# Performance work log

Measured on AMD Instinct MI355X. Metric: run time of the kernel, lower is better.

## Reference

```python
"""One inference step of a 2-layer hybrid diffusion / flow-matching backbone.

Layer pattern (interleaved, M = 2 token mixers, each widened with a SiLU gate
path Mamba-block style, so each layer is a single adaLN-modulated sub-layer):
  layer 0: Fourier token mixer (FNet-style real 2-D DFT over (positions, group channels),
           4 channel groups), gated, output projection
  layer 1: windowed grouped-query attention (+-128 tokens) with learned per-head sink
           logit, QK-norm, 2-D axial rotary on latent tokens, gated, output projection

Context (un-noised prefix, modulated by c_ctx) reads only context; latent tokens read
their latent neighbourhood plus all context keys in one softmax (attention layer);
the Fourier mixer treats context and latent as two separate sequences.

Inputs:
  x_prompt   (BATCH, SEQ, D_MODEL)              context tokens of new requests
  x_sample   (DEC_BATCH, DEC_SEQ, D_MODEL)      noisy latent tokens (grid, GRID_W wide)
  cache_k_l1 (DEC_BATCH, PAST_LEN, N_KV_HEADS, HEAD_DIM)  cached context keys, layer 1
  cache_v_l1 (DEC_BATCH, PAST_LEN, N_KV_HEADS, HEAD_DIM)  cached context values, layer 1
  c          (DEC_BATCH, D_MODEL)               conditioning vector of latent requests
  c_ctx      (D_MODEL,)                         learned conditioning vector for context
  + per-layer weights.
Output tuple:
  (y_prompt (BATCH, SEQ, D_MODEL),
   y_sample (DEC_BATCH, DEC_SEQ, D_MODEL),
   new_k_l1 (BATCH, SEQ, N_KV_HEADS, HEAD_DIM),
   new_v_l1 (BATCH, SEQ, N_KV_HEADS, HEAD_DIM))
"""
import jax, jax.numpy as jnp
from jax import lax

D_MODEL = 1024
BATCH = 16
SEQ = 256
DEPTH = 2
DEC_BATCH = 2
DEC_SEQ = 1024
PAST_LEN = 256

GRID_W = 64
N_MIXERS = 2
BRANCH_WIDTH = D_MODEL
N_FOURIER_GROUPS = 4
HEAD_DIM = 64
N_HEADS = BRANCH_WIDTH // HEAD_DIM
N_KV_HEADS = 4
GQA_GROUP = N_HEADS // N_KV_HEADS
KV_WIDTH = N_KV_HEADS * HEAD_DIM
WINDOW = 128
BLOCK = 128
ROPE_THETA = 10000.0
EPS = 1e-6
NEG_INF = -1e30


def rms_norm(x, w):
    xf = x.astype(jnp.float32)
    y = xf * lax.rsqrt(jnp.mean(xf * xf, axis=-1, keepdims=True) + EPS)
    return (y * w.astype(jnp.float32)).astype(x.dtype)


def modulation(cond, w_mod, b_mod):
    m = jax.nn.silu(cond) @ w_mod + b_mod
    shift, scale, gate = jnp.split(m[:, None, :], 3, axis=-1)
    return shift, scale, gate


def modulated_norm(x, cond, norm_w, w_mod, b_mod):
    shift, scale, gate = modulation(cond, w_mod, b_mod)
    return rms_norm(x, norm_w) * (1 + scale) + shift, gate


def fourier_mix(u):
    b, s, e = u.shape
    ug = u.astype(jnp.float32).reshape(b, s, N_FOURIER_GROUPS, e // N_FOURIER_GROUPS)
    f = jnp.fft.fft2(ug, axes=(1, 3), norm="ortho")
    return jnp.real(f).reshape(b, s, e).astype(u.dtype)


def fourier_layer(x, cond, norm_w, w_mod, b_mod, w_in, w_out):
    h, gate = modulated_norm(x, cond, norm_w, w_mod, b_mod)
    u, z = jnp.split(h @ w_in, 2, axis=-1)
    y = fourier_mix(u) * jax.nn.silu(z)
    return x + gate * (y @ w_out)


def attn_project(h, w_in, q_norm_w, k_norm_w):
    b, s, _ = h.shape
    q, k, v, z = jnp.split(h @ w_in, [BRANCH_WIDTH, BRANCH_WIDTH + KV_WIDTH,
                                      BRANCH_WIDTH + 2 * KV_WIDTH], axis=-1)
    q = rms_norm(q.reshape(b, s, N_KV_HEADS, GQA_GROUP, HEAD_DIM), q_norm_w)
    k = rms_norm(k.reshape(b, s, N_KV_HEADS, HEAD_DIM), k_norm_w)
    v = v.reshape(b, s, N_KV_HEADS, HEAD_DIM)
    return q, k, v, z


def axial_rope_tables(s):
    rows = s // GRID_W
    row = jnp.repeat(jnp.arange(rows, dtype=jnp.float32), GRID_W)
    col = jnp.tile(jnp.arange(GRID_W, dtype=jnp.float32), rows)
    n_freq = HEAD_DIM // 4
    inv = ROPE_THETA ** (-jnp.arange(n_freq, dtype=jnp.float32) / n_freq)
    ang = jnp.concatenate([row[:, None] * inv, col[:, None] * inv], axis=-1)
    return jnp.cos(ang), jnp.sin(ang)


def apply_rope(x, cos, sin):
    shp = (cos.shape[0],) + (1,) * (x.ndim - 3) + (cos.shape[1],)
    c, s_ = cos.reshape(shp), sin.reshape(shp)
    xf = x.astype(jnp.float32)
    x1, x2 = jnp.split(xf, 2, axis=-1)
    return jnp.concatenate([x1 * c - x2 * s_, x1 * s_ + x2 * c], axis=-1).astype(x.dtype)


def sink_softmax(scores, sink):
    s_col = jnp.broadcast_to(sink.astype(jnp.float32).reshape(N_KV_HEADS, GQA_GROUP, 1, 1),
                             scores.shape[:-1] + (1,))
    p = jax.nn.softmax(jnp.concatenate([scores, s_col], axis=-1), axis=-1)
    return p[..., :-1]


def context_attention(q, k, v, sink):
    b, s = q.shape[:2]
    nq = s // BLOCK
    scale = HEAD_DIM ** -0.5
    qb = jnp.moveaxis(q.reshape(b, nq, BLOCK, N_KV_HEADS, GQA_GROUP, HEAD_DIM), 1, 0)
    kf, vf = k.astype(jnp.float32), v.astype(jnp.float32)

    def one_block(qi):
        sc = jnp.einsum("bqkgd,bjkd->bkgqj", qi.astype(jnp.float32), kf) * scale
        p = sink_softmax(sc, sink)
        return jnp.einsum("bkgqj,bjkd->bqkgd", p, vf)

    o = lax.map(one_block, qb)
    return jnp.moveaxis(o, 0, 1).reshape(b, s, BRANCH_WIDTH).astype(q.dtype)


def latent_attention(q, k, v, k_ctx, v_ctx, sink):
    b, s = q.shape[:2]
    nb = s // BLOCK
    scale = HEAD_DIM ** -0.5
    pad = ((0, 0), (BLOCK, BLOCK), (0, 0), (0, 0))
    kp = jnp.pad(k.astype(jnp.float32), pad).reshape(b, nb + 2, BLOCK, N_KV_HEADS, HEAD_DIM)
    vp = jnp.pad(v.astype(jnp.float32), pad).reshape(b, nb + 2, BLOCK, N_KV_HEADS, HEAD_DIM)
    kb = jnp.concatenate([kp[:, :-2], kp[:, 1:-1], kp[:, 2:]], axis=2)
    vb = jnp.concatenate([vp[:, :-2], vp[:, 1:-1], vp[:, 2:]], axis=2)
    qb = q.astype(jnp.float32).reshape(b, nb, BLOCK, N_KV_HEADS, GQA_GROUP, HEAD_DIM)
    kc, vc = k_ctx.astype(jnp.float32), v_ctx.astype(jnp.float32)

    s_loc = jnp.einsum("bnqkgd,bnjkd->bnkgqj", qb, kb) * scale
    n_i = jnp.arange(nb)[:, None, None]
    q_i = jnp.arange(BLOCK)[None, :, None]
    k_j = jnp.arange(3 * BLOCK)[None, None, :]
    kpos = n_i * BLOCK + k_j - BLOCK
    qpos = n_i * BLOCK + q_i
    valid = (jnp.abs(kpos - qpos) <= WINDOW) & (kpos >= 0) & (kpos < s)
    s_loc = jnp.where(valid[None, :, None, None], s_loc, NEG_INF)
    s_ctx = jnp.einsum("bnqkgd,bjkd->bnkgqj", qb, kc) * scale

    p = sink_softmax(jnp.concatenate([s_loc, s_ctx], axis=-1), sink)
    p_loc, p_ctx = p[..., :3 * BLOCK], p[..., 3 * BLOCK:]
    o = (jnp.einsum("bnkgqj,bnjkd->bnqkgd", p_loc, vb)
         + jnp.einsum("bnkgqj,bjkd->bnqkgd", p_ctx, vc))
    return o.reshape(b, s, BRANCH_WIDTH).astype(q.dtype)


def attn_layer_context(x, cond, norm_w, w_mod, b_mod, w_in, q_norm_w, k_norm_w, sink, w_out):
    h, gate = modulated_norm(x, cond, norm_w, w_mod, b_mod)
    q, k, v, z = attn_project(h, w_in, q_norm_w, k_norm_w)
    o = context_attention(q, k, v, sink)
    return x + gate * ((o * jax.nn.silu(z)) @ w_out), k, v


def attn_layer_latent(x, cond, k_ctx, v_ctx, norm_w, w_mod, b_mod, w_in, q_norm_w, k_norm_w,
                      sink, w_out):
    h, gate = modulated_norm(x, cond, norm_w, w_mod, b_mod)
    q, k, v, z = attn_project(h, w_in, q_norm_w, k_norm_w)
    cos, sin = axial_rope_tables(x.shape[1])
    q, k = apply_rope(q, cos, sin), apply_rope(k, cos, sin)
    o = latent_attention(q, k, v, k_ctx, v_ctx, sink)
    return x + gate * ((o * jax.nn.silu(z)) @ w_out)


def setup_inputs(seed: int = 0) -> dict:
    key = jax.random.key(seed)
    ks = jax.random.split(key, 24)
    f32 = jnp.float32
    D, E = D_MODEL, BRANCH_WIDTH
    nrm = lambda k, shape, s: jax.random.normal(k, shape, f32) * s
    return {
        "x_prompt": nrm(ks[0], (BATCH, SEQ, D), 1.0),
        "x_sample": nrm(ks[1], (DEC_BATCH, DEC_SEQ, D), 1.0),
        "cache_k_l1": nrm(ks[2], (DEC_BATCH, PAST_LEN, N_KV_HEADS, HEAD_DIM), 1.0),
        "cache_v_l1": nrm(ks[3], (DEC_BATCH, PAST_LEN, N_KV_HEADS, HEAD_DIM), 1.0),
        "c": nrm(ks[4], (DEC_BATCH, D), 1.0),
        "c_ctx": nrm(ks[5], (D,), 1.0),
        "norm_w_l0": 1.0 + nrm(ks[6], (D,), 0.02),
        "w_mod_l0": nrm(ks[7], (D, 3 * D), 0.5 * D ** -0.5),
        "b_mod_l0": nrm(ks[8], (3 * D,), 0.02),
        "w_in_l0": nrm(ks[9], (D, 2 * E), D ** -0.5),
        "w_out_l0": nrm(ks[10], (E, D), E ** -0.5),
        "norm_w_l1": 1.0 + nrm(ks[11], (D,), 0.02),
        "w_mod_l1": nrm(ks[12], (D, 3 * D), 0.5 * D ** -0.5),
        "b_mod_l1": nrm(ks[13], (3 * D,), 0.02),
        "w_in_l1": nrm(ks[14], (D, 2 * E + 2 * KV_WIDTH), D ** -0.5),
        "q_norm_w_l1": 1.0 + nrm(ks[15], (HEAD_DIM,), 0.02),
        "k_norm_w_l1": 1.0 + nrm(ks[16], (HEAD_DIM,), 0.02),
        "sink_l1": nrm(ks[17], (N_HEADS,), 0.5),
        "w_out_l1": nrm(ks[18], (E, D), E ** -0.5),
    }


def reference(x_prompt, x_sample, cache_k_l1, cache_v_l1, c, c_ctx,
              norm_w_l0, w_mod_l0, b_mod_l0, w_in_l0, w_out_l0,
              norm_w_l1, w_mod_l1, b_mod_l1, w_in_l1, q_norm_w_l1, k_norm_w_l1, sink_l1,
              w_out_l1):
    fourier_params = (norm_w_l0, w_mod_l0, b_mod_l0, w_in_l0, w_out_l0)
    attn_params = (norm_w_l1, w_mod_l1, b_mod_l1, w_in_l1, q_norm_w_l1, k_norm_w_l1, sink_l1,
                   w_out_l1)
    layer_params = (fourier_params, attn_params)
    cond_ctx = c_ctx[None, :]
    xp, xs = x_prompt, x_sample
    new_k_l1, new_v_l1 = None, None
    for i in range(DEPTH):
        p = layer_params[i]
        if i % N_MIXERS == 0:
            xp = fourier_layer(xp, cond_ctx, *p)
            xs = fourier_layer(xs, c, *p)
        else:
            xp, new_k_l1, new_v_l1 = attn_layer_context(xp, cond_ctx, *p)
            xs = attn_layer_latent(xs, c, cache_k_l1, cache_v_l1, *p)
    return (xp, xs, new_k_l1, new_v_l1)
```

## Files before the change

kernel.hip:

```cpp
#include <hip/hip_runtime.h>
#include <hip/hip_cooperative_groups.h>
#include <stdint.h>
#include <cstdio>
namespace cg = cooperative_groups;

#ifndef SINGLE_LAUNCH
#define SINGLE_LAUNCH 1
#endif

typedef unsigned short bf16_t;
typedef short bf16x8 __attribute__((ext_vector_type(8)));
typedef float f32x16 __attribute__((ext_vector_type(16)));
typedef float f32x4 __attribute__((ext_vector_type(4)));
typedef unsigned u32x4 __attribute__((ext_vector_type(4)));
typedef unsigned u32x2 __attribute__((ext_vector_type(2)));
#define DEVI __device__ __forceinline__

constexpr int NTOK = 6144, NCTX = 4096, D = 1024;
constexpr float EPSV = 1e-6f;
constexpr float LOG2E = 1.4426950408889634f;

constexpr size_t WS_MOD = 0;
constexpr size_t WS_WT0IN = 1 << 20;
constexpr size_t WS_WT0OUT = WS_WT0IN + (size_t)2048 * 1024 * 2;
constexpr size_t WS_WT1IN = WS_WT0OUT + (size_t)1024 * 1024 * 2;
constexpr size_t WS_WT1OUT = WS_WT1IN + (size_t)2560 * 1024 * 2;
constexpr size_t WS_TW256 = WS_WT1OUT + (size_t)1024 * 1024 * 2;
constexpr size_t WS_TS256 = WS_TW256 + (size_t)512 * 256 * 2;
constexpr size_t WS_TS1024 = WS_TS256 + (size_t)256 * 512 * 2;
constexpr size_t WS_ROPEC = WS_TS1024 + (size_t)1024 * 2048 * 2;
constexpr size_t WS_ROPES = WS_ROPEC + (size_t)1024 * 32 * 4;
constexpr size_t WS_KC = WS_ROPES + (size_t)1024 * 32 * 4;
constexpr size_t WS_VCT = WS_KC + (size_t)2 * 256 * 256 * 2;
constexpr size_t WS_H = WS_VCT + (size_t)2 * 256 * 256 * 2;
constexpr size_t WS_U = WS_H + (size_t)NTOK * D * 2;
constexpr size_t WS_SZ = WS_U + (size_t)NTOK * D * 2;
constexpr size_t WS_VT = WS_SZ + (size_t)NTOK * D * 2;
constexpr size_t WS_Y = WS_VT + (size_t)NTOK * 2048 * 2;
constexpr size_t WS_X1 = WS_Y + (size_t)NTOK * D * 2;
constexpr size_t WS_Q = WS_X1 + (size_t)NTOK * D * 4;
constexpr size_t WS_KB = WS_Q + (size_t)NTOK * D * 2;
constexpr size_t WS_VTB = WS_KB + (size_t)NTOK * 256 * 2;
constexpr size_t WS_BAR = WS_VTB + (size_t)NTOK * 256 * 2;
constexpr size_t WS_CNT = WS_BAR + 14336;
constexpr size_t WS_ROWSS = WS_BAR + 16384;
constexpr size_t WS_BIAS1 = WS_ROWSS + 6144 * 4;
constexpr size_t WS_MODP = WS_BIAS1 + 3 * 2560 * 4;
constexpr size_t WS_END = WS_MODP + (size_t)4 * 18432 * 4;

struct Params {
    const float *x_prompt, *x_sample, *cache_k, *cache_v, *c, *c_ctx;
    const float *norm_w0, *w_mod0, *b_mod0, *w_in0, *w_out0;
    const float *norm_w1, *w_mod1, *b_mod1, *w_in1, *qnw, *knw, *sink, *w_out1;
    float* out;
    unsigned char* ws;
    long long ph_lo, ph_hi;
};

DEVI unsigned cvt_pk_bf16(float lo, float hi) { unsigned r; asm("v_cvt_pk_bf16_f32 %0, %1, %2" : "=v"(r) : "v"(lo), "v"(hi)); return r; }
DEVI bf16_t f2bf(float f) { return (bf16_t)(cvt_pk_bf16(f, 0.f) & 0xffffu); }
DEVI float silu_f(float v) { return v * __builtin_amdgcn_rcpf(1.f + __expf(-v)); }
DEVI int swap23(int x) { return (x & ~12) | ((x & 4) << 1) | ((x & 8) >> 1); }
DEVI int cond_of(int m) { return m < NCTX ? 0 : 1 + ((m - NCTX) >> 10); }

DEVI void st8(bf16_t* p, u32x2 a, u32x2 b) {
    const auto r0 = __builtin_amdgcn_permlane32_swap(a.x, b.x, false, false);
    const auto r1 = __builtin_amdgcn_permlane32_swap(a.y, b.y, false, false);
    u32x4 w; w.x = r0[0]; w.y = r1[0]; w.z = r0[1]; w.w = r1[1];
    *(u32x4*)p = w;
}
DEVI void put8(unsigned char* wl, int r, int c, u32x2 a, u32x2 b) {
    const auto r0 = __builtin_amdgcn_permlane32_swap(a.x, b.x, false, false);
    const auto r1 = __builtin_amdgcn_permlane32_swap(a.y, b.y, false, false);
    u32x4 w; w.x = r0[0]; w.y = r1[0]; w.z = r0[1]; w.w = r1[1];
    *(u32x4*)(wl + r * 128 + ((c ^ (r & 7)) << 4)) = w;
}
template <int ROWS, class RowPtr>
DEVI void flush8(const unsigned char* wl, int lane, const RowPtr& rowptr) {
#pragma unroll
    for (int i = 0; i < ROWS / 8; ++i) {
        const int r = i * 8 + (lane >> 3), c = lane & 7;
        const u32x4 w = *(const u32x4*)(wl + r * 128 + ((c ^ (r & 7)) << 4));
        *(u32x4*)(rowptr(r) + c * 8) = w;
    }
}
DEVI float xhalf_sum(float x) { const auto r = __builtin_amdgcn_permlane32_swap(__float_as_uint(x), __float_as_uint(x), false, false); return __uint_as_float(r[0]) + __uint_as_float(r[1]); }
DEVI float xhalf_max(float x) { const auto r = __builtin_amdgcn_permlane32_swap(__float_as_uint(x), __float_as_uint(x), false, false); return fmaxf(__uint_as_float(r[0]), __uint_as_float(r[1])); }

DEVI void glds16(const void* g, void* l) { __builtin_amdgcn_global_load_lds(g, l, 16, 0, 0); }

template <int MB = 2, class Epi>
DEVI void gemm_tile(const bf16_t* __restrict__ A, int lda, const bf16_t* __restrict__ B, int ldb, int nk,
                    unsigned char* lds, const Epi& epi, int m0, int n0) {
    const int tid = threadIdx.x, lane = tid & 63, wid = tid >> 6, wr = wid >> 1, wc = wid & 1;
    const int srow = tid >> 3;
    const int slc = (tid & 7) ^ ((tid >> 4) & 7);
    const bf16_t* gA = A + (size_t)(m0 + srow) * lda + slc * 8;
    const bf16_t* gB = B + (size_t)(n0 + srow) * ldb + slc * 8;
    const int fr = lane & 31, fh = lane >> 5, sw = (lane >> 1) & 7;
    const unsigned aoff = (wr * 32 * MB + fr) * 128, boff = 16384 + (wc * 64 + fr) * 128;
    f32x16 acc[MB][2];
#pragma unroll
    for (int i = 0; i < MB; ++i)
#pragma unroll
        for (int j = 0; j < 2; ++j)
#pragma unroll
            for (int r = 0; r < 16; ++r) acc[i][j][r] = 0.f;
    {
        unsigned char* la = lds + tid * 16;
#pragma unroll
        for (int i = 0; i < 4; ++i) {
            if (i < 2 * MB) glds16(gA + (size_t)i * 32 * lda, la + i * 4096);
            glds16(gB + (size_t)i * 32 * ldb, la + 16384 + i * 4096);
        }
        la += 32768;
#pragma unroll
        for (int i = 0; i < 4; ++i) {
            if (i < 2 * MB) glds16(gA + (size_t)i * 32 * lda + 64, la + i * 4096);
            glds16(gB + (size_t)i * 32 * ldb + 64, la + 16384 + i * 4096);
        }
    }
    for (int kt = 0; kt < nk; ++kt) {
        if (kt == 0) {
            if (MB == 2) asm volatile("s_waitcnt vmcnt(8) lgkmcnt(0)" ::: "memory"); else asm volatile("s_waitcnt vmcnt(6) lgkmcnt(0)" ::: "memory");
            __builtin_amdgcn_sched_barrier(0); __builtin_amdgcn_s_barrier(); __builtin_amdgcn_sched_barrier(0);
        } else {
            asm volatile("s_waitcnt vmcnt(0)" ::: "memory");
            __syncthreads();
        }
        if (kt >= 1 && kt + 1 < nk) {
            unsigned char* la = lds + ((kt + 1) & 1) * 32768 + tid * 16;
            const int ko = (kt + 1) * 64;
#pragma unroll
            for (int i = 0; i < 4; ++i) {
                if (i < 2 * MB) glds16(gA + (size_t)i * 32 * lda + ko, la + i * 4096);
                glds16(gB + (size_t)i * 32 * ldb + ko, la + 16384 + i * 4096);
            }
        }
        const unsigned char* base = lds + (kt & 1) * 32768;
        bf16x8 af[4][2], bfr[4][2];
#define LDFRAG(ks) { const int ch = ((2 * (ks) + fh) ^ sw) * 16; \
            af[ks][0] = *(const bf16x8*)(base + aoff + ch); bfr[ks][0] = *(const bf16x8*)(base + boff + ch); \
            bfr[ks][1] = *(const bf16x8*)(base + boff + 4096 + ch); if (MB == 2) af[ks][1] = *(const bf16x8*)(base + aoff + 4096 + ch); }
#define MFMA4(ks) { acc[0][0] = __builtin_amdgcn_mfma_f32_32x32x16_bf16(bfr[ks][0], af[ks][0], acc[0][0], 0, 0, 0); \
            acc[0][1] = __builtin_amdgcn_mfma_f32_32x32x16_bf16(bfr[ks][1], af[ks][0], acc[0][1], 0, 0, 0); \
            if (MB == 2) { acc[MB - 1][0] = __builtin_amdgcn_mfma_f32_32x32x16_bf16(bfr[ks][0], af[ks][1], acc[MB - 1][0], 0, 0, 0); \
            acc[MB - 1][1] = __builtin_amdgcn_mfma_f32_32x32x16_bf16(bfr[ks][1], af[ks][1], acc[MB - 1][1], 0, 0, 0); } }
        LDFRAG(0) LDFRAG(1)
        __builtin_amdgcn_sched_barrier(0);
        MFMA4(0) LDFRAG(2)
        __builtin_amdgcn_sched_barrier(0);
        MFMA4(1) LDFRAG(3)
        __builtin_amdgcn_sched_barrier(0);
        MFMA4(2)
        __builtin_amdgcn_sched_barrier(0);
        MFMA4(3)
#undef LDFRAG
#undef MFMA4
    }
    epi(acc, m0 + wr * 32 * MB, n0 + wc * 64, fr, fh, lds + wid * 8192);
    __syncthreads();
}

DEVI int xcd_remap(int t, int T) { return (t & 7) * (T >> 3) + (t >> 3); }

DEVI void mod_item(const Params& p, int it, unsigned char* lds) {
    const int tid = threadIdx.x;
    const int ks = it & 3, lc = it >> 2, l = lc / 48, cc = lc % 48;
    float* sc = (float*)lds;
    for (int i = tid; i < 768; i += 256) {
        const int cv = i >> 8, k = ks * 256 + (i & 255);
        const float cval = cv == 0 ? p.c_ctx[k] : p.c[(cv - 1) * 1024 + k];
        sc[i] = silu_f(cval);
    }
    __syncthreads();
    const float* W = (l ? p.w_mod1 : p.w_mod0) + (size_t)ks * 256 * 3072;
    const int cg4 = tid & 15, rg = tid >> 4, c0 = cc * 64 + cg4 * 4;
    f32x4 w[16];
#pragma unroll
    for (int i = 0; i < 16; ++i) w[i] = *(const f32x4*)(W + (size_t)(rg + 16 * i) * 3072 + c0);
    f32x4 a0 = {0.f, 0.f, 0.f, 0.f}, a1 = a0, a2 = a0;
#pragma unroll
    for (int i = 0; i < 16; ++i) { const int k = rg + 16 * i; a0 += sc[k] * w[i]; a1 += sc[256 + k] * w[i]; a2 += sc[512 + k] * w[i]; }
    float* red = (float*)(lds + 12288);
#pragma unroll
    for (int e = 0; e < 4; ++e) {
        red[(rg * 3 + 0) * 64 + cg4 * 4 + e] = a0[e];
        red[(rg * 3 + 1) * 64 + cg4 * 4 + e] = a1[e];
        red[(rg * 3 + 2) * 64 + cg4 * 4 + e] = a2[e];
    }
    __syncthreads();
    if (tid < 192) {
        const int cv = tid >> 6, j = tid & 63;
        float s = 0.f;
#pragma unroll
        for (int r = 0; r < 16; ++r) s += red[(r * 3 + cv) * 64 + j];
        float* modp = (float*)(p.ws + WS_MODP) + (size_t)ks * 18432;
        __hip_atomic_store(&modp[(l * 3 + cv) * 3072 + cc * 64 + j], s, __ATOMIC_RELAXED, __HIP_MEMORY_SCOPE_AGENT);
    }
    asm volatile("s_waitcnt vmcnt(0)" ::: "memory");
    __syncthreads();
    if (tid == 0) __hip_atomic_fetch_add((unsigned*)(p.ws + WS_CNT), 1u, __ATOMIC_RELAXED, __HIP_MEMORY_SCOPE_AGENT);
}

struct TrDesc { const float* src; bf16_t* dst; int N, kt, nt; };
DEVI TrDesc tr_desc(const Params& p, int idx) {
    TrDesc d;
    if (idx < 512) { d.src = p.w_in0; d.dst = (bf16_t*)(p.ws + WS_WT0IN); d.N = 2048; }
    else if (idx < 768) { idx -= 512; d.src = p.w_out0; d.dst = (bf16_t*)(p.ws + WS_WT0OUT); d.N = 1024; }
    else if (idx < 1408) { idx -= 768; d.src = p.w_in1; d.dst = (bf16_t*)(p.ws + WS_WT1IN); d.N = 2560; }
    else { idx -= 1408; d.src = p.w_out1; d.dst = (bf16_t*)(p.ws + WS_WT1OUT); d.N = 1024; }
    const int ntn = d.N >> 6;
    d.kt = idx / ntn; d.nt = idx % ntn;
    return d;
}
DEVI void transpose_items(const Params& p, int first, int end, int stride, unsigned char* lds) {
    const int tid = threadIdx.x;
    float* tl = (float*)lds;
    if (first >= end) return;
    f32x4 v[4];
    TrDesc d = tr_desc(p, first);
#pragma unroll
    for (int pass = 0; pass < 4; ++pass) v[pass] = *(const f32x4*)(d.src + (size_t)(d.kt * 64 + pass * 16 + (tid >> 4)) * d.N + d.nt * 64 + (tid & 15) * 4);
    for (int idx = first; idx < end; idx += stride) {
#pragma unroll
        for (int pass = 0; pass < 4; ++pass) {
            const int r = pass * 16 + (tid >> 4), c4 = (tid & 15) * 4;
#pragma unroll
            for (int e = 0; e < 4; ++e) tl[r * 65 + c4 + e] = v[pass][e];
        }
        const TrDesc cur = d;
        if (idx + stride < end) {
            d = tr_desc(p, idx + stride);
#pragma unroll
            for (int pass = 0; pass < 4; ++pass) v[pass] = *(const f32x4*)(d.src + (size_t)(d.kt * 64 + pass * 16 + (tid >> 4)) * d.N + d.nt * 64 + (tid & 15) * 4);
        }
        __syncthreads();
#pragma unroll
        for (int pass = 0; pass < 2; ++pass) {
            const int n = pass * 32 + (tid >> 3), kc = tid & 7;
            float x[8];
#pragma unroll
            for (int j = 0; j < 8; ++j) x[j] = tl[(kc * 8 + j) * 65 + n];
            u32x4 w;
            w.x = cvt_pk_bf16(x[0], x[1]); w.y = cvt_pk_bf16(x[2], x[3]); w.z = cvt_pk_bf16(x[4], x[5]); w.w = cvt_pk_bf16(x[6], x[7]);
            *(u32x4*)(cur.dst + (size_t)(cur.nt * 64 + n) * 1024 + cur.kt * 64 + kc * 8) = w;
        }
        __syncthreads();
    }
}

DEVI void phase0(const Params& p, unsigned char* lds) {
    for (int it = blockIdx.x; it < 384; it += gridDim.x) mod_item(p, it, lds);
    transpose_items(p, (blockIdx.x + 128) % gridDim.x, 1664, gridDim.x, lds);
    const int gt = blockIdx.x * 256 + threadIdx.x, gs = gridDim.x * 256;
    bf16_t* tw256 = (bf16_t*)(p.ws + WS_TW256);
    bf16_t* ts256 = (bf16_t*)(p.ws + WS_TS256);
    bf16_t* ts1024 = (bf16_t*)(p.ws + WS_TS1024);
    float* lut = (float*)(lds + 32768);
    __syncthreads();
    for (int r = threadIdx.x; r < 1024; r += 256) lut[r] = cospif((float)r * (1.f / 512.f));
    __syncthreads();
    for (int i = gt; i < 512 * 256; i += gs) {
        const int m = i >> 8, j = i & 255, which = m >> 8, cp = m & 255;
        const int r = ((cp * j) & 255) << 2;
        tw256[i] = f2bf(which ? lut[(r - 256) & 1023] : lut[r]);
    }
    for (int i = gt; i < 256 * 512; i += gs) {
        const int sp = i >> 9, k2 = i & 511, which = k2 >> 8, s0 = k2 & 255;
        const int r = ((sp * s0) & 255) << 2;
        ts256[i] = f2bf((which ? -lut[(r - 256) & 1023] : lut[r]) * (1.f / 256.f));
    }
    for (int i = gt; i < 1024 * 2048; i += gs) {
        const int sp = i >> 11, k2 = i & 2047, which = k2 >> 10, s0 = k2 & 1023;
        const int r = (sp * s0) & 1023;
        ts1024[i] = f2bf((which ? -lut[(r - 256) & 1023] : lut[r]) * (1.f / 512.f));
    }
    float* ropec = (float*)(p.ws + WS_ROPEC);
    float* ropes = (float*)(p.ws + WS_ROPES);
    for (int i = gt; i < 1024 * 32; i += gs) {
        const int pos = i >> 5, f = i & 31;
        const int row = pos >> 6, col = pos & 63;
        const float inv = powf(10000.f, -(float)(f & 15) * (1.f / 16.f));
        const float ang = (float)(f < 16 ? row : col) * inv;
        float s, c; sincosf(ang, &s, &c);
        ropec[i] = c; ropes[i] = s;
    }
    for (int i = gt; i < NTOK; i += gs) ((float*)(p.ws + WS_ROWSS))[i] = 0.f;
    bf16_t* kc = (bf16_t*)(p.ws + WS_KC);
    bf16_t* vct = (bf16_t*)(p.ws + WS_VCT);
    for (int i = gt; i < 2 * 256 * 256; i += gs) {
        kc[i] = f2bf(p.cache_k[i]);
        const int b = i >> 16, kvh = (i >> 14) & 3, d = (i >> 8) & 63, pp = i & 255;
        const int key = swap23(pp);
        vct[i] = f2bf(p.cache_v[((b * 256 + key) * 4 + kvh) * 64 + d]);
    }
}

DEVI void phase_norm(const Params& p, int layer, const float* lmod  ) {
    const int lane = threadIdx.x & 63, wid = threadIdx.x >> 6;
    const float* nw = layer ? p.norm_w1 : p.norm_w0;
    bf16_t* H = (bf16_t*)(p.ws + WS_H);
    for (int row = blockIdx.x * 4 + wid; row < NTOK; row += gridDim.x * 4) {
        const float* xr;
        if (layer == 0) xr = row < NCTX ? p.x_prompt + (size_t)row * D : p.x_sample + (size_t)(row - NCTX) * D;
        else xr = (const float*)(p.ws + WS_X1) + (size_t)row * D;
        const float* mv = lmod + cond_of(row) * 2048;
        f32x4 v[4];
        float ss = 0.f;
#pragma unroll
        for (int i = 0; i < 4; ++i) {
            v[i] = *(const f32x4*)(xr + i * 256 + lane * 4);
            ss += v[i][0] * v[i][0] + v[i][1] * v[i][1] + v[i][2] * v[i][2] + v[i][3] * v[i][3];
        }
#pragma unroll
        for (int o = 32; o >= 1; o >>= 1) ss += __shfl_xor(ss, o);
        const float rstd = rsqrtf(ss * (1.f / 1024.f) + EPSV);
#pragma unroll
        for (int i = 0; i < 4; ++i) {
            const int k = i * 256 + lane * 4;
            const f32x4 w = *(const f32x4*)(nw + k);
            const f32x4 sh = *(const f32x4*)(mv + k);
            const f32x4 scl = *(const f32x4*)(mv + 1024 + k);
            float h[4];
#pragma unroll
            for (int e = 0; e < 4; ++e) h[e] = (v[i][e] * rstd * w[e]) * (1.f + scl[e]) + sh[e];
            u32x2 o; o.x = cvt_pk_bf16(h[0], h[1]); o.y = cvt_pk_bf16(h[2], h[3]);
            *(u32x2*)(H + (size_t)row * D + k) = o;
        }
    }
}

DEVI void bias1_items(const Params& p) {
    const int lane = threadIdx.x & 63, gw = blockIdx.x * 4 + (threadIdx.x >> 6), nw = gridDim.x * 4;
    const float* mod1 = (const float*)(p.ws + WS_MOD) + 3 * 3072;
    const bf16_t* WT = (const bf16_t*)(p.ws + WS_WT1IN);
    float* bias1 = (float*)(p.ws + WS_BIAS1);
    for (int n = gw; n < 2560; n += nw) {
        float w[16];
        const u32x4 r0 = *(const u32x4*)(WT + (size_t)n * 1024 + lane * 16), r1 = *(const u32x4*)(WT + (size_t)n * 1024 + lane * 16 + 8);
        const unsigned rr[8] = {r0.x, r0.y, r0.z, r0.w, r1.x, r1.y, r1.z, r1.w};
#pragma unroll
        for (int i = 0; i < 8; ++i) { w[2 * i] = __uint_as_float(rr[i] << 16); w[2 * i + 1] = __uint_as_float(rr[i] & 0xffff0000u); }
        float s[3];
#pragma unroll
        for (int cv = 0; cv < 3; ++cv) {
            float a = 0.f;
#pragma unroll
            for (int q = 0; q < 4; ++q) {
                const f32x4 sh = *(const f32x4*)(mod1 + cv * 3072 + lane * 16 + q * 4);
#pragma unroll
                for (int e = 0; e < 4; ++e) a += sh[e] * w[q * 4 + e];
            }
#pragma unroll
            for (int o = 32; o >= 1; o >>= 1) a += __shfl_xor(a, o);
            s[cv] = a;
        }
        if (lane == 0) { bias1[n] = s[0]; bias1[2560 + n] = s[1]; bias1[5120 + n] = s[2]; }
    }
}

struct EpiInL0 {
    bf16_t *U, *SZ;
    DEVI void operator()(const f32x16 (&acc)[2][2], int mbase, int nbase, int fr, int fh, unsigned char* wl) const {
        const bool isz = nbase >= 1024;
        bf16_t* dst = isz ? SZ : U;
        const int nb0 = isz ? nbase - 1024 : nbase;
        u32x2 keep = {0u, 0u};
#pragma unroll
        for (int mb = 0; mb < 2; ++mb)
#pragma unroll
            for (int nb = 0; nb < 2; ++nb)
#pragma unroll
                for (int g = 0; g < 4; ++g) {
                    const int m = mbase + mb * 32 + fr, n = nb0 + nb * 32 + 8 * g + 4 * fh;
                    float v[4];
#pragma unroll
                    for (int e = 0; e < 4; ++e) { v[e] = acc[mb][nb][4 * g + e]; if (isz) v[e] = silu_f(v[e]); }
                    u32x2 o; o.x = cvt_pk_bf16(v[0], v[1]); o.y = cvt_pk_bf16(v[2], v[3]);
                    if ((g & 1) == 0) keep = o; else put8(wl, mb * 32 + fr, nb * 4 + (g - 1) + fh, keep, o);
                }
        flush8<64>(wl, fh * 32 + fr, [&](int r) { return dst + (size_t)(mbase + r) * D + nb0; });
    }
};

struct EpiChanDft {
    bf16_t* VT; int g;
    DEVI void operator()(const f32x16 (&acc)[2][2], int mbase, int nbase, int fr, int fh, unsigned char* wl) const {
        int S, bgi, s0; bf16_t* base;
        if (nbase < NCTX) { S = 256; bgi = (nbase >> 8) * 4 + g; s0 = nbase & 255; base = VT; }
        else { const int t = nbase - NCTX; S = 1024; bgi = (t >> 10) * 4 + g; s0 = t & 1023; base = VT + (size_t)64 * 256 * 512; }
        u32x2 keep = {0u, 0u};
#pragma unroll
        for (int mb = 0; mb < 2; ++mb)
#pragma unroll
            for (int nb = 0; nb < 2; ++nb)
#pragma unroll
                for (int gq = 0; gq < 4; ++gq) {
                    const int m = mbase + mb * 32 + fr, which = m >> 8, cp = m & 255;
                    const int s = s0 + nb * 32 + 8 * gq + 4 * fh;
                    u32x2 o; o.x = cvt_pk_bf16(acc[mb][nb][4 * gq], acc[mb][nb][4 * gq + 1]); o.y = cvt_pk_bf16(acc[mb][nb][4 * gq + 2], acc[mb][nb][4 * gq + 3]);
                    if ((gq & 1) == 0) keep = o; else put8(wl, mb * 32 + fr, nb * 4 + (gq - 1) + fh, keep, o);
                }
        flush8<64>(wl, fh * 32 + fr, [&](int r) { const int m = mbase + r; return base + ((size_t)bgi * 256 + (m & 255)) * (2 * S) + (m >> 8) * S + s0; });
    }
};

template <int MB> struct EpiSeqDft {
    const bf16_t* SZ; bf16_t* Y; int tok0, g;
    DEVI void operator()(const f32x16 (&acc)[MB][2], int mbase, int nbase, int fr, int fh, unsigned char* wl) const {
        u32x2 keep = {0u, 0u};
#pragma unroll
        for (int mb = 0; mb < MB; ++mb)
#pragma unroll
            for (int nb = 0; nb < 2; ++nb)
#pragma unroll
                for (int gq = 0; gq < 4; ++gq) {
                    const int tok = tok0 + mbase + mb * 32 + fr;
                    const int col = g * 256 + nbase + nb * 32 + 8 * gq + 4 * fh;
                    const u32x2 z = *(const u32x2*)(SZ + (size_t)tok * D + col);
                    const float z0 = __uint_as_float(z.x << 16), z1 = __uint_as_float(z.x & 0xffff0000u);
                    const float z2 = __uint_as_float(z.y << 16), z3 = __uint_as_float(z.y & 0xffff0000u);
                    u32x2 o; o.x = cvt_pk_bf16(acc[mb][nb][4 * gq] * z0, acc[mb][nb][4 * gq + 1] * z1);
                    o.y = cvt_pk_bf16(acc[mb][nb][4 * gq + 2] * z2, acc[mb][nb][4 * gq + 3] * z3);
                    if ((gq & 1) == 0) keep = o; else put8(wl, mb * 32 + fr, nb * 4 + (gq - 1) + fh, keep, o);
                }
        flush8<32 * MB>(wl, fh * 32 + fr, [&](int r) { return Y + (size_t)(tok0 + mbase + r) * D + g * 256 + nbase; });
    }
};

#define DPP_ADD(x, CTRL) ((x) + __uint_as_float((unsigned)__builtin_amdgcn_update_dpp(0, (int)__float_as_uint(x), CTRL, 0xF, 0xF, true)))
DEVI float row16_sum(float x) {
    x = DPP_ADD(x, 0xB1);
    x = DPP_ADD(x, 0x4E);
    x = DPP_ADD(x, 0x141);
    x = DPP_ADD(x, 0x140);
    return x;
}
template <bool NEXT, int MB> struct EpiOut {
    const float* xa; const float* xb;
    const float* mod;
    float* out;
    const float* nw1; const float* mod1; bf16_t* Hn; float* rowss;
    DEVI void operator()(const f32x16 (&acc)[MB][2], int mbase, int nbase, int fr, int fh, unsigned char* wl) const {
        const int lane = fh * 32 + fr, c4 = lane & 15, rsub = lane >> 4;
        const int cv = cond_of(mbase);
        const int n = nbase + c4 * 4;
        const f32x4 gv = *(const f32x4*)(mod + cv * 3072 + 2048 + n);
        f32x4 hv = {0.f, 0.f, 0.f, 0.f};
        if (NEXT) {
            const f32x4 w = *(const f32x4*)(nw1 + n);
            const f32x4 sc = *(const f32x4*)(mod1 + cv * 3072 + 1024 + n);
#pragma unroll
            for (int e = 0; e < 4; ++e) hv[e] = w[e] * (1.f + sc[e]);
        }
#pragma unroll
        for (int mb = 0; mb < MB; ++mb) {
#pragma unroll
            for (int nb = 0; nb < 2; ++nb)
#pragma unroll
                for (int g = 0; g < 4; ++g) {
                    f32x4 a = {acc[mb][nb][4 * g], acc[mb][nb][4 * g + 1], acc[mb][nb][4 * g + 2], acc[mb][nb][4 * g + 3]};
                    *(f32x4*)(wl + fr * 256 + (((nb * 8 + 2 * g + fh) ^ (fr & 15)) << 4)) = a;
                }
#pragma unroll
            for (int i = 0; i < 8; ++i) {
                const int r = i * 4 + rsub, m = mbase + mb * 32 + r;
                const f32x4 a = *(const f32x4*)(wl + r * 256 + ((c4 ^ (r & 15)) << 4));
                const float* xr = m < NCTX ? xa + (size_t)m * D : xb + (size_t)(m - NCTX) * D;
                const f32x4 xv = *(const f32x4*)(xr + n);
                f32x4 o;
#pragma unroll
                for (int e = 0; e < 4; ++e) o[e] = xv[e] + gv[e] * a[e];
                *(f32x4*)(out + (size_t)m * D + n) = o;
                if (NEXT) {
                    float ss = (o[0] * o[0] + o[1] * o[1]) + (o[2] * o[2] + o[3] * o[3]);
                    ss = row16_sum(ss);
                    if (c4 == 0) atomicAdd(rowss + m, ss);
                    u32x2 hb; hb.x = cvt_pk_bf16(o[0] * hv[0], o[1] * hv[1]); hb.y = cvt_pk_bf16(o[2] * hv[2], o[3] * hv[3]);
                    *(u32x2*)(Hn + (size_t)m * D + n) = hb;
                }
            }
        }
    }
};

struct EpiInL1 {
    const float *qnw, *knw, *ropec, *ropes;
    bf16_t *Q, *KB, *VTB, *SZ;
    float *outk, *outv;
    const float* rowss; const float* bias1;
    DEVI void operator()(const f32x16 (&acc_in)[2][2], int mbase, int nbase, int fr, int fh, unsigned char* wl) const {
        const bool lat = mbase >= NCTX;
        u32x2 keep1 = {0u, 0u}, keep2 = {0u, 0u};
        f32x16 acc[2][2];
        {
            const float* bp = bias1 + cond_of(mbase) * 2560 + nbase;
#pragma unroll
            for (int mb = 0; mb < 2; ++mb) {
                const float rstd = rsqrtf(rowss[mbase + mb * 32 + fr] * (1.f / 1024.f) + EPSV);
#pragma unroll
                for (int nb = 0; nb < 2; ++nb)
#pragma unroll
                    for (int g = 0; g < 4; ++g) {
                        const f32x4 bv = *(const f32x4*)(bp + nb * 32 + 8 * g + 4 * fh);
#pragma unroll
                        for (int e = 0; e < 4; ++e) acc[mb][nb][4 * g + e] = acc_in[mb][nb][4 * g + e] * rstd + bv[e];
                    }
            }
// ... 183 lines not shown
            pf.u.x = cvt_pk_bf16(s[8 * s2 + 0], s[8 * s2 + 1]); pf.u.y = cvt_pk_bf16(s[8 * s2 + 2], s[8 * s2 + 3]);
            pf.u.z = cvt_pk_bf16(s[8 * s2 + 4], s[8 * s2 + 5]); pf.u.w = cvt_pk_bf16(s[8 * s2 + 6], s[8 * s2 + 7]);
#pragma unroll
            for (int db = 0; db < 2; ++db) O[db] = __builtin_amdgcn_mfma_f32_32x32x16_bf16(vf[s2 * 2 + db], pf.v, O[db], 0, 0, 0);
        }
    };
    LOADKV(0, kA, vA)
    *(u32x4*)(lds + kst) = kA; *(u32x4*)(lds + vst) = vA;
    if (nblk > 1) LOADKV(1, kA, vA)
    if (nblk > 2) LOADKV(2, kB, vB)
    __syncthreads();
    for (int j = 0; j < nblk; j += 2) {
        compute(j);
        if (j + 1 < nblk) { *(u32x4*)(lds + 8192 + kst) = kA; *(u32x4*)(lds + 8192 + vst) = vA; }
        if (j + 3 < nblk) LOADKV(j + 3, kA, vA)
        __syncthreads();
        if (j + 1 < nblk) {
            compute(j + 1);
            if (j + 2 < nblk) { *(u32x4*)(lds + kst) = kB; *(u32x4*)(lds + vst) = vB; }
            if (j + 4 < nblk) LOADKV(j + 4, kB, vB)
            __syncthreads();
        }
    }
#undef LOADKV
    const float il = 1.f / l_run;
    u32x2 keepy = {0u, 0u};
#pragma unroll
    for (int db = 0; db < 2; ++db)
#pragma unroll
        for (int g = 0; g < 4; ++g) {
            const int col = head * 64 + db * 32 + 8 * g + 4 * fh;
            const u32x2 z = *(const u32x2*)(SZ + (size_t)qtok * D + col);
            const float z0 = __uint_as_float(z.x << 16), z1 = __uint_as_float(z.x & 0xffff0000u);
            const float z2 = __uint_as_float(z.y << 16), z3 = __uint_as_float(z.y & 0xffff0000u);
            u32x2 o; o.x = cvt_pk_bf16(O[db][4 * g] * il * z0, O[db][4 * g + 1] * il * z1);
            o.y = cvt_pk_bf16(O[db][4 * g + 2] * il * z2, O[db][4 * g + 3] * il * z3);
            if ((g & 1) == 0) keepy = o; else put8(lds + w * 8192, fr, db * 4 + (g - 1) + fh, keepy, o);
        }
    flush8<32>(lds + w * 8192, lane, [&](int r) { return Y + (size_t)(tb + qb * 32 + r) * D + head * 64; });
    __syncthreads();
}


#define XB_TMO      128
#define XB_XCNT(j)  (256  + 64 * (j))
#define XB_XSUB(j)  (1280 + 64 * (j))
#define XB_XGEN(j)  (2304 + 64 * (j))
#define XB_TOP      3328
#define XB_TOPGEN   3392
#define XCD_BAR_WORDS 3456
#define XB_SPIN_CAP (1u << 18)
#define LAS __attribute__((address_space(3)))
DEVI unsigned xb_ld(unsigned* p)              { return __hip_atomic_load(p, __ATOMIC_RELAXED, __HIP_MEMORY_SCOPE_AGENT); }
DEVI unsigned xb_add(unsigned* p, unsigned v) { return __hip_atomic_fetch_add(p, v, __ATOMIC_RELAXED, __HIP_MEMORY_SCOPE_AGENT); }
DEVI unsigned xb_xcc_id() { return (unsigned)__builtin_amdgcn_s_getreg((3 << 11) | 20) & 0xFu; }
#define XB_SPIN(cond, bar) do { unsigned _sp = 0; while (cond) { __builtin_amdgcn_s_sleep(1); \
    if ((++_sp & 255u) == 0u) { if (xb_ld(&(bar)[XB_TMO])) break; if (_sp > XB_SPIN_CAP) { atomicAdd(&(bar)[XB_TMO], 1u); break; } } } } while (0)
struct XcdBarrier { unsigned* bar; unsigned x; volatile LAS unsigned* st; };
DEVI XcdBarrier xcd_barrier_post(unsigned* bar, volatile LAS unsigned* st) {
    XcdBarrier b; b.bar = bar; b.x = xb_xcc_id(); b.st = st;
    if (threadIdx.x == 0) (void)xb_add(&bar[XB_XCNT(b.x)], 1u);
    return b;
}
DEVI void xcd_barrier_complete(unsigned* bar, unsigned x, unsigned& nloc, unsigned& nx) {
    const unsigned G = gridDim.x * gridDim.y * gridDim.z;
    unsigned sum, cnt, mine, sp = 0u;
    for (;;) {
        sum = 0u; cnt = 0u; mine = 0u;
#pragma unroll
        for (unsigned j = 0; j < 16; ++j) { const unsigned c = xb_ld(&bar[XB_XCNT(j)]); sum += c; cnt += (c > 0u) ? 1u : 0u; mine = (j == x) ? c : mine; }
        if (sum == G) break;
        __builtin_amdgcn_s_sleep(1);
        if ((++sp & 255u) == 0u) { if (xb_ld(&bar[XB_TMO])) break; if (sp > XB_SPIN_CAP) { atomicAdd(&bar[XB_TMO], 1u); break; } }
    }
    nloc = mine > 0u ? mine : 1u; nx = cnt > 0u ? cnt : 1u;
}
DEVI void xcd_barrier(const XcdBarrier& b) {
    asm volatile("s_waitcnt vmcnt(0)" ::: "memory");
    __syncthreads();
    if (threadIdx.x == 0) {
        unsigned* bar = b.bar;
        __builtin_amdgcn_s_waitcnt(0);
        unsigned nloc = b.st[0], nx = b.st[1];
        if (nloc == 0u) { xcd_barrier_complete(bar, b.x, nloc, nx); b.st[0] = nloc; b.st[1] = nx; }
        const unsigned old = xb_add(&bar[XB_XSUB(b.x)], 1u);
        const unsigned gen = old / nloc;
        if (old + 1u == (gen + 1u) * nloc) {
            __builtin_amdgcn_fence(__ATOMIC_RELEASE, "agent");
            asm volatile("s_waitcnt vmcnt(0)" ::: "memory");
            const unsigned og = xb_add(&bar[XB_TOP], 1u);
            const unsigned tg = og / nx;
            if (og + 1u == (tg + 1u) * nx) xb_add(&bar[XB_TOPGEN], 1u);
            else XB_SPIN(xb_ld(&bar[XB_TOPGEN]) == tg, bar);
            __builtin_amdgcn_fence(__ATOMIC_ACQUIRE, "agent");
            xb_add(&bar[XB_XGEN(b.x)], 1u);
            asm volatile("s_waitcnt vmcnt(0)" ::: "memory");
        } else {
            XB_SPIN(xb_ld(&bar[XB_XGEN(b.x)]) == gen, bar);
            __builtin_amdgcn_fence(__ATOMIC_ACQUIRE, "agent");
            asm volatile("s_waitcnt vmcnt(0)" ::: "memory");
        }
    }
    __syncthreads();
}

DEVI void run_phase(const Params& p, int ph, unsigned char* lds) {
    const int G = gridDim.x;
    bf16_t* H = (bf16_t*)(p.ws + WS_H);
    bf16_t* U = (bf16_t*)(p.ws + WS_U);
    bf16_t* SZ = (bf16_t*)(p.ws + WS_SZ);
    bf16_t* VT = (bf16_t*)(p.ws + WS_VT);
    bf16_t* Y = (bf16_t*)(p.ws + WS_Y);
    float* X1 = (float*)(p.ws + WS_X1);
    const float* mod = (const float*)(p.ws + WS_MOD);
    switch (ph) {
    case 0: {
        phase0(p, lds);
        if (threadIdx.x == 0) {
            unsigned* cnt = (unsigned*)(p.ws + WS_CNT); unsigned sp = 0;
            while (__hip_atomic_load(cnt, __ATOMIC_RELAXED, __HIP_MEMORY_SCOPE_AGENT) < 384u) { __builtin_amdgcn_s_sleep(4); if (++sp > (1u << 22)) break; }
        }
        __syncthreads();
        const float* modp = (const float*)(p.ws + WS_MODP);
        if (blockIdx.x < 72) {
            const int i = blockIdx.x * 256 + threadIdx.x, l = i / 9216, j = i % 3072;
            float s = (l ? p.b_mod1 : p.b_mod0)[j];
#pragma unroll
            for (int ks = 0; ks < 4; ++ks) s += __hip_atomic_load(modp + ks * 18432 + i, __ATOMIC_RELAXED, __HIP_MEMORY_SCOPE_AGENT);
            ((float*)(p.ws + WS_MOD))[i] = s;
        }
        float* lmod = (float*)lds;
        {
            float tmp[24];
#pragma unroll
            for (int q = 0; q < 24; ++q) {
                const int i = threadIdx.x + 256 * q, src_i = (i >> 11) * 3072 + (i & 2047);
                float s = p.b_mod0[i & 2047];
#pragma unroll
                for (int ks = 0; ks < 4; ++ks) s += __hip_atomic_load(modp + ks * 18432 + src_i, __ATOMIC_RELAXED, __HIP_MEMORY_SCOPE_AGENT);
                tmp[q] = s;
            }
#pragma unroll
            for (int q = 0; q < 24; ++q) lmod[threadIdx.x + 256 * q] = tmp[q];
        }
        __syncthreads();
        phase_norm(p, 0, lmod);
    } break;
    case 2: {
        EpiInL0 e{U, SZ};
        for (int t = blockIdx.x; t < 768; t += G) {
            const int tt = xcd_remap(t, 768);
            gemm_tile(H, D, (const bf16_t*)(p.ws + WS_WT0IN), D, 16, lds, e, (tt >> 4) * 128, (tt & 15) * 128);
        }
    } break;
    case 3: {
        bias1_items(p);
        for (int t = blockIdx.x; t < 768; t += G) {
            const int tt = xcd_remap(t, 768);
            const int mt = tt & 3, g = (tt >> 2) & 3, nt = tt >> 4;
            EpiChanDft e{VT, g};
            gemm_tile((const bf16_t*)(p.ws + WS_TW256), 256, U + g * 256, D, 4, lds, e, mt * 128, nt * 128);
        }
    } break;
    case 4: {
        for (int t = blockIdx.x; t < 512; t += G) {
            if (t < 256) {
                const int nt = t & 1, mt = (t >> 1) & 15, bg = t >> 5;
                EpiSeqDft<1> e{SZ, Y, NCTX + (bg >> 2) * 1024, bg & 3};
                gemm_tile<1>((const bf16_t*)(p.ws + WS_TS1024), 2048, VT + (size_t)64 * 256 * 512 + (size_t)bg * 256 * 2048, 2048, 32, lds, e, mt * 64, nt * 128);
            } else {
                const int u = t - 256, nt = u & 1, mt = (u >> 1) & 1, bg = u >> 2;
                EpiSeqDft<2> e{SZ, Y, (bg >> 2) * 256, bg & 3};
                gemm_tile<2>((const bf16_t*)(p.ws + WS_TS256), 512, VT + (size_t)bg * 256 * 512, 512, 8, lds, e, mt * 128, nt * 128);
            }
        }
    } break;
    case 5: {
        EpiOut<true, 2> e{p.x_prompt, p.x_sample, mod, X1, p.norm_w1, mod + 3 * 3072, H, (float*)(p.ws + WS_ROWSS)};
        EpiOut<true, 1> e1{p.x_prompt, p.x_sample, mod, X1, p.norm_w1, mod + 3 * 3072, H, (float*)(p.ws + WS_ROWSS)};
        if (G == 512) {
            if (blockIdx.x < 256) { const int tt = xcd_remap(blockIdx.x, 256); gemm_tile<2>(Y, D, (const bf16_t*)(p.ws + WS_WT0OUT), D, 16, lds, e, (tt >> 3) * 128, (tt & 7) * 128); }
            else { const int tt = xcd_remap(blockIdx.x - 256, 256); gemm_tile<1>(Y, D, (const bf16_t*)(p.ws + WS_WT0OUT), D, 16, lds, e1, 4096 + (tt >> 3) * 64, (tt & 7) * 128); }
        } else
        for (int t = blockIdx.x; t < 384; t += G) {
            const int tt = xcd_remap(t, 384);
            gemm_tile(Y, D, (const bf16_t*)(p.ws + WS_WT0OUT), D, 16, lds, e, (tt >> 3) * 128, (tt & 7) * 128);
        }
    } break;
    case 7: {
        EpiInL1 e{p.qnw, p.knw, (const float*)(p.ws + WS_ROPEC), (const float*)(p.ws + WS_ROPES),
                  (bf16_t*)(p.ws + WS_Q), (bf16_t*)(p.ws + WS_KB), (bf16_t*)(p.ws + WS_VTB), SZ,
                  p.out + (size_t)NTOK * D, p.out + (size_t)NTOK * D + (size_t)NCTX * 256,
                  (const float*)(p.ws + WS_ROWSS), (const float*)(p.ws + WS_BIAS1)};
        for (int t = blockIdx.x; t < 960; t += G) {
            const int tt = xcd_remap(t, 960);
            gemm_tile(H, D, (const bf16_t*)(p.ws + WS_WT1IN), D, 16, lds, e, (tt / 20) * 128, (tt % 20) * 128);
        }
    } break;
    case 8: {
        if (G == 512) {
            if (blockIdx.x < 256) attn_item(p, blockIdx.x, lds);
            else { attn_item(p, 256 + 2 * (blockIdx.x - 256), lds); attn_item(p, 257 + 2 * (blockIdx.x - 256), lds); }
        } else
            for (int t = blockIdx.x; t < 768; t += G) attn_item(p, t, lds);
    } break;
    case 9: {
        EpiOut<false, 2> e{X1, X1 + (size_t)NCTX * D, mod + 3 * 3072, p.out, nullptr, nullptr, nullptr, nullptr};
        EpiOut<false, 1> e1{X1, X1 + (size_t)NCTX * D, mod + 3 * 3072, p.out, nullptr, nullptr, nullptr, nullptr};
        if (G == 512) {
            if (blockIdx.x < 256) { const int tt = xcd_remap(blockIdx.x, 256); gemm_tile<2>(Y, D, (const bf16_t*)(p.ws + WS_WT1OUT), D, 16, lds, e, (tt >> 3) * 128, (tt & 7) * 128); }
            else { const int tt = xcd_remap(blockIdx.x - 256, 256); gemm_tile<1>(Y, D, (const bf16_t*)(p.ws + WS_WT1OUT), D, 16, lds, e1, 4096 + (tt >> 3) * 64, (tt & 7) * 128); }
        } else
        for (int t = blockIdx.x; t < 384; t += G) {
            const int tt = xcd_remap(t, 384);
            gemm_tile(Y, D, (const bf16_t*)(p.ws + WS_WT1OUT), D, 16, lds, e, (tt >> 3) * 128, (tt & 7) * 128);
        }
    } break;
    }
}

__global__ void __launch_bounds__(256, 2) mega(Params p) {
    __shared__ __attribute__((aligned(16))) unsigned char lds[65536 + 16];
    cg::grid_group grid = cg::this_grid();
#if SINGLE_LAUNCH
    volatile LAS unsigned* st = (volatile LAS unsigned*)(lds + 65536);
    if (threadIdx.x < 4) st[threadIdx.x] = 0u;
    __syncthreads();
    XcdBarrier bar = xcd_barrier_post((unsigned*)(p.ws + WS_BAR), st);
    if (p.ph_hi == 777) grid.sync();
#ifndef REP_PH
#define REP_PH -1
#endif
#ifndef REP_SY
#define REP_SY 0
#endif
#define PH(n) run_phase(p, n, lds); if (REP_PH == n) run_phase(p, n, lds);
#define SY() xcd_barrier(bar); if (REP_SY) xcd_barrier(bar);
#else
    const int lo = (int)p.ph_lo, hi = (int)p.ph_hi;
#define PH(n) if (lo <= n && n < hi) run_phase(p, n, lds);
#define SY()
#endif
    PH(0) SY() PH(2) SY() PH(3) SY() PH(4) SY() PH(5) SY() PH(7) SY() PH(8) SY() PH(9)
}

extern "C" void kernel_launch(void* const* d_in, const int* in_sizes, int n_in, void* d_out, int out_size, void* d_ws, size_t ws_size, hipStream_t stream) {
    static int grid_blocks = 0;
    if (!grid_blocks) {
        int dev = 0, cus = 0, per_cu = 0;
        hipGetDevice(&dev);
        hipDeviceGetAttribute(&cus, hipDeviceAttributeMultiprocessorCount, dev);
        hipOccupancyMaxActiveBlocksPerMultiprocessor(&per_cu, mega, 256, 0);
        if (per_cu > 2) per_cu = 2;
        if (per_cu < 1) per_cu = 1;
        grid_blocks = cus * per_cu;
    }
    Params p{};
    const float* const* in = (const float* const*)d_in;
    p.x_prompt = in[0]; p.x_sample = in[1]; p.cache_k = in[2]; p.cache_v = in[3]; p.c = in[4]; p.c_ctx = in[5];
    p.norm_w0 = in[6]; p.w_mod0 = in[7]; p.b_mod0 = in[8]; p.w_in0 = in[9]; p.w_out0 = in[10];
    p.norm_w1 = in[11]; p.w_mod1 = in[12]; p.b_mod1 = in[13]; p.w_in1 = in[14]; p.qnw = in[15]; p.knw = in[16]; p.sink = in[17]; p.w_out1 = in[18];
    p.out = (float*)d_out; p.ws = (unsigned char*)d_ws;
#if SINGLE_LAUNCH
    p.ph_lo = 0; p.ph_hi = 10;
    hipMemsetAsync((unsigned char*)d_ws + WS_BAR, 0, 16384, stream);
    void* args[] = {&p};
    hipError_t e = hipLaunchCooperativeKernel((void*)mega, dim3(grid_blocks), dim3(256), args, 0, stream);
    if (e != hipSuccess) fprintf(stderr, "cooperative launch failed: %s (grid %d)\n", hipGetErrorString(e), grid_blocks);
#else
    for (int ph = 0; ph < 10; ++ph) {
        p.ph_lo = ph; p.ph_hi = ph + 1;
        hipLaunchKernelGGL(mega, dim3(grid_blocks), dim3(256), 0, stream, p);
    }
#endif
}
```

Baseline: 295.4 us.

## Prefetch next row in norm, use DPP wave reductions, move bias1 to idle blocks

```diff
diff --git a/kernel.hip b/kernel.hip
--- a/kernel.hip
+++ b/kernel.hip
@@ -84,6 +84,14 @@
         *(u32x4*)(rowptr(r) + c * 8) = w;
     }
 }
+#define DPP_ADD0(x, CTRL) ((x) + __uint_as_float((unsigned)__builtin_amdgcn_update_dpp(0, (int)__float_as_uint(x), CTRL, 0xF, 0xF, true)))
+DEVI float wave_sum(float x) {
+    x = DPP_ADD0(x, 0xB1); x = DPP_ADD0(x, 0x4E); x = DPP_ADD0(x, 0x141); x = DPP_ADD0(x, 0x140);
+    const auto r = __builtin_amdgcn_permlane16_swap(__float_as_uint(x), __float_as_uint(x), false, false);
+    x = __uint_as_float(r[0]) + __uint_as_float(r[1]);
+    const auto q = __builtin_amdgcn_permlane32_swap(__float_as_uint(x), __float_as_uint(x), false, false);
+    return __uint_as_float(q[0]) + __uint_as_float(q[1]);
+}
 DEVI float xhalf_sum(float x) { const auto r = __builtin_amdgcn_permlane32_swap(__float_as_uint(x), __float_as_uint(x), false, false); return __uint_as_float(r[0]) + __uint_as_float(r[1]); }
 DEVI float xhalf_max(float x) { const auto r = __builtin_amdgcn_permlane32_swap(__float_as_uint(x), __float_as_uint(x), false, false); return fmaxf(__uint_as_float(r[0]), __uint_as_float(r[1])); }
 
@@ -301,20 +309,31 @@
     const int lane = threadIdx.x & 63, wid = threadIdx.x >> 6;
     const float* nw = layer ? p.norm_w1 : p.norm_w0;
     bf16_t* H = (bf16_t*)(p.ws + WS_H);
-    for (int row = blockIdx.x * 4 + wid; row < NTOK; row += gridDim.x * 4) {
-        const float* xr;
-        if (layer == 0) xr = row < NCTX ? p.x_prompt + (size_t)row * D : p.x_sample + (size_t)(row - NCTX) * D;
-        else xr = (const float*)(p.ws + WS_X1) + (size_t)row * D;
+    const int stride = gridDim.x * 4;
+    auto rowptr = [&](int row) -> const float* {
+        if (layer == 0) return row < NCTX ? p.x_prompt + (size_t)row * D : p.x_sample + (size_t)(row - NCTX) * D;
+        return (const float*)(p.ws + WS_X1) + (size_t)row * D;
+    };
+    int row = blockIdx.x * 4 + wid;
+    if (row >= NTOK) return;
+    f32x4 v[4], vn[4];
+    {
+        const float* xr = rowptr(row);
+#pragma unroll
+        for (int i = 0; i < 4; ++i) v[i] = *(const f32x4*)(xr + i * 256 + lane * 4);
+    }
+    for (; row < NTOK; row += stride) {
+        const int nrow = row + stride;
+        if (nrow < NTOK) {
+            const float* xr = rowptr(nrow);
+#pragma unroll
+            for (int i = 0; i < 4; ++i) vn[i] = *(const f32x4*)(xr + i * 256 + lane * 4);
+        }
         const float* mv = lmod + cond_of(row) * 2048;
-        f32x4 v[4];
         float ss = 0.f;
 #pragma unroll
-        for (int i = 0; i < 4; ++i) {
-            v[i] = *(const f32x4*)(xr + i * 256 + lane * 4);
-            ss += v[i][0] * v[i][0] + v[i][1] * v[i][1] + v[i][2] * v[i][2] + v[i][3] * v[i][3];
-        }
-#pragma unroll
-        for (int o = 32; o >= 1; o >>= 1) ss += __shfl_xor(ss, o);
+        for (int i = 0; i < 4; ++i) ss += v[i][0] * v[i][0] + v[i][1] * v[i][1] + v[i][2] * v[i][2] + v[i][3] * v[i][3];
+        ss = wave_sum(ss);
         const float rstd = rsqrtf(ss * (1.f / 1024.f) + EPSV);
 #pragma unroll
         for (int i = 0; i < 4; ++i) {
@@ -328,11 +347,13 @@
             u32x2 o; o.x = cvt_pk_bf16(h[0], h[1]); o.y = cvt_pk_bf16(h[2], h[3]);
             *(u32x2*)(H + (size_t)row * D + k) = o;
         }
-    }
-}
-
-DEVI void bias1_items(const Params& p) {
-    const int lane = threadIdx.x & 63, gw = blockIdx.x * 4 + (threadIdx.x >> 6), nw = gridDim.x * 4;
+#pragma unroll
+        for (int i = 0; i < 4; ++i) v[i] = vn[i];
+    }
+}
+
+DEVI void bias1_items(const Params& p, int lb, int nb) {
+    const int lane = threadIdx.x & 63, gw = lb * 4 + (threadIdx.x >> 6), nw = nb * 4;
     const float* mod1 = (const float*)(p.ws + WS_MOD) + 3 * 3072;
     const bf16_t* WT = (const bf16_t*)(p.ws + WS_WT1IN);
     float* bias1 = (float*)(p.ws + WS_BIAS1);
@@ -352,9 +373,7 @@
 #pragma unroll
                 for (int e = 0; e < 4; ++e) a += sh[e] * w[q * 4 + e];
             }
-#pragma unroll
-            for (int o = 32; o >= 1; o >>= 1) a += __shfl_xor(a, o);
-            s[cv] = a;
+            s[cv] = wave_sum(a);
         }
         if (lane == 0) { bias1[n] = s[0]; bias1[2560 + n] = s[1]; bias1[5120 + n] = s[2]; }
     }
@@ -844,9 +863,10 @@
             const int tt = xcd_remap(t, 768);
             gemm_tile(H, D, (const bf16_t*)(p.ws + WS_WT0IN), D, 16, lds, e, (tt >> 4) * 128, (tt & 15) * 128);
         }
+        if (G == 512) { if (blockIdx.x >= 256) bias1_items(p, blockIdx.x - 256, 256); }
+        else bias1_items(p, blockIdx.x, G);
     } break;
     case 3: {
-        bias1_items(p);
         for (int t = blockIdx.x; t < 768; t += G) {
             const int tt = xcd_remap(t, 768);
             const int mt = tt & 3, g = (tt >> 2) & 3, nt = tt >> 4;
```

New measurement: 291.4 us. About the same (-1.4%).
